# Kernel optimization log

Hardware: AMD Instinct MI355X
Metric: run time of the kernel (lower is better)

## Reference

```python
import math
import jax, jax.numpy as jnp
from jax import lax
import numpy as np

D_MODEL = 1024
BATCH = 32
SEQ = 256
DEPTH = 4
DEC_BATCH = 2
DEC_SEQ = 4096
PAST_LEN = 512

GRID_W = 64
EPS = 1e-6
Q_BLOCK = 128
ROPE_BASE = 10000.0

CHUNK = 128
SG_WIDTH = 512
SG_GROUPS = 8
SG_GROUP_DIM = SG_WIDTH // SG_GROUPS
DIFF_HEADS = 4
DIFF_HEAD_DIM = 64
DIFF_WIDTH = DIFF_HEADS * 2 * DIFF_HEAD_DIM
NA_HEADS = 8
NA_HEAD_DIM = 64
NA_WIDTH = NA_HEADS * NA_HEAD_DIM
NA_WIN_R = 8
NA_WIN_C = 16
FNET_GROUPS = 4
FNET_WIDTH = D_MODEL
FNET_GROUP_DIM = FNET_WIDTH // FNET_GROUPS

N_BRANCH = 4
IN_SIZES = (SG_WIDTH, SG_WIDTH, SG_WIDTH,
            DIFF_WIDTH, DIFF_WIDTH, DIFF_WIDTH, DIFF_WIDTH,
            NA_WIDTH, NA_WIDTH, NA_WIDTH, NA_WIDTH,
            FNET_WIDTH, N_BRANCH * D_MODEL)
IN_WIDTH = sum(IN_SIZES)
IN_SPLITS = tuple(int(v) for v in np.cumsum(IN_SIZES)[:-1])


def rms_norm(x, g):
    xf = x.astype(jnp.float32)
    y = xf * lax.rsqrt(jnp.mean(xf * xf, axis=-1, keepdims=True) + EPS)
    return (y * g.astype(jnp.float32)).astype(x.dtype)


def axial_rope(x, n_tokens):
    dh = x.shape[-1]
    half = dh // 2
    nf = half // 2
    t = jnp.arange(n_tokens)
    row = (t // GRID_W).astype(jnp.float32)
    col = (t % GRID_W).astype(jnp.float32)
    inv = ROPE_BASE ** (-jnp.arange(nf, dtype=jnp.float32) / nf)

    def rot(xp, pos):
        ang = pos[:, None] * inv[None, :]
        cos = jnp.cos(ang)[None, :, None, None, :]
        sin = jnp.sin(ang)[None, :, None, None, :]
        x1, x2 = xp[..., :nf], xp[..., nf:]
        return jnp.concatenate([x1 * cos - x2 * sin, x2 * cos + x1 * sin], axis=-1)

    xf = x.astype(jnp.float32)
    return jnp.concatenate([rot(xf[..., :half], row), rot(xf[..., half:], col)], axis=-1).astype(x.dtype)


def _query_blocks(q):
    b, sq = q.shape[:2]
    return jnp.moveaxis(q.reshape((b, sq // Q_BLOCK, Q_BLOCK) + q.shape[2:]), 1, 0)


def _merge_blocks(o):
    o = jnp.moveaxis(o, 0, 1)
    return o.reshape((o.shape[0], o.shape[1] * o.shape[2]) + o.shape[3:])


def diff_attention(q, k, v, lam):
    scale = DIFF_HEAD_DIM ** -0.5

    def block(qb):
        s = jnp.einsum('bqhmd,bkhmd->bhmqk', qb, k, preferred_element_type=jnp.float32) * scale
        p = jax.nn.softmax(s, axis=-1)
        a = p[:, :, 0] - lam * p[:, :, 1]
        return jnp.einsum('bhqk,bkhe->bqhe', a.astype(v.dtype), v)

    return _merge_blocks(lax.map(block, _query_blocks(q)))


def context_attention(q, k, v):
    scale = q.shape[-1] ** -0.5

    def block(qb):
        s = jnp.einsum('bqhd,bkhd->bhqk', qb, k, preferred_element_type=jnp.float32) * scale
        p = jax.nn.softmax(s, axis=-1).astype(v.dtype)
        return jnp.einsum('bhqk,bkhd->bqhd', p, v)

    return _merge_blocks(lax.map(block, _query_blocks(q)))


def neighbourhood_attention(q, k, v, ck, cv, rpb):
    b, s, h, dh = q.shape
    rows = s // GRID_W
    kr = min(NA_WIN_R, rows)
    scale = dh ** -0.5
    r = jnp.arange(rows)
    r0 = jnp.clip(r - kr // 2, 0, rows - kr)
    row_idx = r0[:, None] + jnp.arange(kr)[None, :]
    c = jnp.arange(GRID_W)
    c0 = jnp.clip(c - NA_WIN_C // 2, 0, GRID_W - NA_WIN_C)
    in_win = (c[None, :] >= c0[:, None]) & (c[None, :] < c0[:, None] + NA_WIN_C)

    qg = q.reshape(b, rows, GRID_W, h, dh)
    kg = k.reshape(b, rows, GRID_W, h, dh)[:, row_idx]
    vg = v.reshape(b, rows, GRID_W, h, dh)[:, row_idx]

    s_loc = jnp.einsum('brqhd,brjkhd->brhqjk', qg, kg, preferred_element_type=jnp.float32) * scale
    dr = row_idx - r[:, None]
    dc = jnp.clip(c[None, :] - c[:, None], -(NA_WIN_C - 1), NA_WIN_C - 1)
    bias = rpb[:, dr[:, :, None, None] + NA_WIN_R - 1, dc[None, None] + NA_WIN_C - 1]
    bias = jnp.transpose(bias, (1, 0, 3, 2, 4)).astype(jnp.float32)
    s_loc = jnp.where(in_win[None, None, None, :, None, :], s_loc + bias[None], -jnp.inf)
    s_loc = s_loc.reshape(b, rows, h, GRID_W, kr * GRID_W)

    s_ctx = jnp.einsum('brqhd,bkhd->brhqk', qg, ck, preferred_element_type=jnp.float32) * scale
    p = jax.nn.softmax(jnp.concatenate([s_loc, s_ctx], axis=-1), axis=-1).astype(v.dtype)
    p_loc = p[..., :kr * GRID_W].reshape(b, rows, h, GRID_W, kr, GRID_W)
    p_ctx = p[..., kr * GRID_W:]
    out = (jnp.einsum('brhqjk,brjkhd->brqhd', p_loc, vg)
           + jnp.einsum('brhqk,bkhd->brqhd', p_ctx, cv))
    return out.reshape(b, s, h, dh)


def spatial_gating(u, v, g_v, w_s, b_s):
    b, l, _ = v.shape
    vn = rms_norm(v, g_v).reshape(b, l // CHUNK, CHUNK, SG_GROUPS, SG_GROUP_DIM)
    s = jnp.einsum('gpq,bnqgc->bnpgc', w_s, vn) + b_s.T[None, None, :, :, None]
    return u * s.reshape(b, l, SG_WIDTH)


def fourier_mix(h):
    b, l, _ = h.shape
    hg = h.astype(jnp.float32).reshape(b, l, FNET_GROUPS, FNET_GROUP_DIM)
    f = jnp.fft.fft2(hg, axes=(1, 3), norm='ortho').real
    return f.reshape(b, l, FNET_WIDTH).astype(h.dtype)


def trunk_layer(x, cond, l, lp, ctx):
    (w_mod, b_mod, g_pre, g_post, w_in, sg_norm_g, sg_w, sg_b, lq1, lk1, lq2, lk2, subln_g, rpb,
     p_sg, p_diff, p_na, p_fnet, w_o) = lp
    b, s, _ = x.shape
    shift, scale, gate = jnp.split(jax.nn.silu(cond) @ w_mod + b_mod, 3, axis=-1)
    h = rms_norm(x, g_pre) * (1 + scale) + shift
    (sg_u, sg_v, sg_gate, dq, dk, dv, d_gate, nq, nk, nv, n_gate, f_gate, merge) = jnp.split(
        h @ w_in, IN_SPLITS, axis=-1)

    y_sg = spatial_gating(sg_u, sg_v, sg_norm_g, sg_w, sg_b)

    dq = dq.reshape(b, s, DIFF_HEADS, 2, DIFF_HEAD_DIM)
    dk = dk.reshape(b, s, DIFF_HEADS, 2, DIFF_HEAD_DIM)
    dv = dv.reshape(b, s, DIFF_HEADS, 2 * DIFF_HEAD_DIM)
    nq = nq.reshape(b, s, NA_HEADS, NA_HEAD_DIM)
    nk = nk.reshape(b, s, NA_HEADS, NA_HEAD_DIM)
    nv = nv.reshape(b, s, NA_HEADS, NA_HEAD_DIM)
    lam_init = 0.8 - 0.6 * math.exp(-0.3 * l)
    lam = (jnp.exp(jnp.sum(lq1.astype(jnp.float32) * lk1.astype(jnp.float32)))
           - jnp.exp(jnp.sum(lq2.astype(jnp.float32) * lk2.astype(jnp.float32))) + lam_init)

    if ctx is None:
        new_ctx = (dk.reshape(b, s, DIFF_HEADS, 2 * DIFF_HEAD_DIM), dv, nk, nv)
        y_diff = diff_attention(dq, dk, dv, lam)
        y_na = context_attention(nq, nk, nv)
    else:
        ck_d, cv_d, ck_n, cv_n = ctx
        n_ctx = ck_d.shape[1]
        dq = axial_rope(dq, s)
        dk = axial_rope(dk, s)
        k_all = jnp.concatenate([dk, ck_d.reshape(b, n_ctx, DIFF_HEADS, 2, DIFF_HEAD_DIM)], axis=1)
        v_all = jnp.concatenate([dv, cv_d], axis=1)
        y_diff = diff_attention(dq, k_all, v_all, lam)
        y_na = neighbourhood_attention(nq, nk, nv, ck_n, cv_n, rpb)
        new_ctx = None

    y_diff = (rms_norm(y_diff, subln_g) * (1 - lam_init)).reshape(b, s, DIFF_WIDTH)
    y_na = y_na.reshape(b, s, NA_WIDTH)
    y_f = fourier_mix(h)

    g = jax.nn.sigmoid(merge.reshape(b, s, N_BRANCH, D_MODEL))
    mixed = (g[..., 0, :] * ((y_sg * jax.nn.silu(sg_gate)) @ p_sg)
             + g[..., 1, :] * ((y_diff * jax.nn.silu(d_gate)) @ p_diff)
             + g[..., 2, :] * ((y_na * jax.nn.silu(n_gate)) @ p_na)
             + g[..., 3, :] * ((y_f * jax.nn.silu(f_gate)) @ p_fnet))
    out = rms_norm(mixed @ w_o, g_post)
    return x + gate * out, new_ctx


def setup_inputs(seed: int = 0) -> dict:
    key = jax.random.key(seed)
    ks = jax.random.split(key, 32)
    D = D_MODEL

    def nrm(k, shape, s):
        return jax.random.normal(k, shape, jnp.float32) * s

    return {
        "x_prompt": nrm(ks[0], (BATCH, SEQ, D), 1.0),
        "x_sample": nrm(ks[1], (DEC_BATCH, DEC_SEQ, D), 1.0),
        "cache_diff_k": nrm(ks[2], (DEC_BATCH, DEPTH, PAST_LEN, DIFF_HEADS, 2 * DIFF_HEAD_DIM), 1.0),
        "cache_diff_v": nrm(ks[3], (DEC_BATCH, DEPTH, PAST_LEN, DIFF_HEADS, 2 * DIFF_HEAD_DIM), 1.0),
        "cache_na_k": nrm(ks[4], (DEC_BATCH, DEPTH, PAST_LEN, NA_HEADS, NA_HEAD_DIM), 1.0),
        "cache_na_v": nrm(ks[5], (DEC_BATCH, DEPTH, PAST_LEN, NA_HEADS, NA_HEAD_DIM), 1.0),
        "c": nrm(ks[6], (DEC_BATCH, D), 1.0),
        "c_ctx": nrm(ks[7], (D,), 1.0),
        "w_mod": nrm(ks[8], (DEPTH, D, 3 * D), 0.5 * D ** -0.5),
        "b_mod": nrm(ks[9], (DEPTH, 3 * D), 0.02),
        "g_pre": 1.0 + nrm(ks[10], (DEPTH, D), 0.02),
        "g_post": 1.0 + nrm(ks[11], (DEPTH, D), 0.02),
        "w_in": nrm(ks[12], (DEPTH, D, IN_WIDTH), D ** -0.5),
        "sg_norm_g": 1.0 + nrm(ks[13], (DEPTH, SG_WIDTH), 0.02),
        "sg_w": nrm(ks[14], (DEPTH, SG_GROUPS, CHUNK, CHUNK), CHUNK ** -0.5),
        "sg_b": 1.0 + nrm(ks[15], (DEPTH, SG_GROUPS, CHUNK), 0.1),
        "diff_lam_q1": nrm(ks[16], (DEPTH, DIFF_HEAD_DIM), 0.1),
        "diff_lam_k1": nrm(ks[17], (DEPTH, DIFF_HEAD_DIM), 0.1),
        "diff_lam_q2": nrm(ks[18], (DEPTH, DIFF_HEAD_DIM), 0.1),
        "diff_lam_k2": nrm(ks[19], (DEPTH, DIFF_HEAD_DIM), 0.1),
        "diff_subln_g": 1.0 + nrm(ks[20], (DEPTH, 2 * DIFF_HEAD_DIM), 0.02),
        "na_rpb": nrm(ks[21], (DEPTH, NA_HEADS, 2 * NA_WIN_R - 1, 2 * NA_WIN_C - 1), 0.02),
        "w_proj_sg": nrm(ks[22], (DEPTH, SG_WIDTH, D), SG_WIDTH ** -0.5),
        "w_proj_diff": nrm(ks[23], (DEPTH, DIFF_WIDTH, D), DIFF_WIDTH ** -0.5),
        "w_proj_na": nrm(ks[24], (DEPTH, NA_WIDTH, D), NA_WIDTH ** -0.5),
        "w_proj_fnet": nrm(ks[25], (DEPTH, FNET_WIDTH, D), FNET_WIDTH ** -0.5),
        "w_out": nrm(ks[26], (DEPTH, D, D), D ** -0.5),
    }


def reference(x_prompt, x_sample, cache_diff_k, cache_diff_v, cache_na_k, cache_na_v, c, c_ctx,
              w_mod, b_mod, g_pre, g_post, w_in, sg_norm_g, sg_w, sg_b,
              diff_lam_q1, diff_lam_k1, diff_lam_q2, diff_lam_k2, diff_subln_g, na_rpb,
              w_proj_sg, w_proj_diff, w_proj_na, w_proj_fnet, w_out):
    y_p = x_prompt
    y_s = x_sample
    cond_s = c[:, None, :]
    dk_list, dv_list, nk_list, nv_list = [], [], [], []
    for l in range(DEPTH):
        lp = (w_mod[l], b_mod[l], g_pre[l], g_post[l], w_in[l], sg_norm_g[l], sg_w[l], sg_b[l],
              diff_lam_q1[l], diff_lam_k1[l], diff_lam_q2[l], diff_lam_k2[l], diff_subln_g[l], na_rpb[l],
              w_proj_sg[l], w_proj_diff[l], w_proj_na[l], w_proj_fnet[l], w_out[l])
        y_p, (ndk, ndv, nnk, nnv) = trunk_layer(y_p, c_ctx, l, lp, None)
        dk_list.append(ndk)
        dv_list.append(ndv)
        nk_list.append(nnk)
        nv_list.append(nnv)
        y_s, _ = trunk_layer(y_s, cond_s, l, lp,
# ... rest of the reference not shown
```

## Files before the change

kernel.hip:

```cpp
#include <hip/hip_runtime.h>
#include <hip/hip_cooperative_groups.h>
#include <cstdio>
#include <cstdint>
namespace cg = cooperative_groups;

#define LAS __attribute__((address_space(3)))
typedef unsigned short bf16_t;
typedef short bf16x8 __attribute__((ext_vector_type(8)));
typedef short s16x4 __attribute__((ext_vector_type(4)));
typedef float f32x4 __attribute__((ext_vector_type(4)));
typedef float f32x16 __attribute__((ext_vector_type(16)));
typedef unsigned u32x4 __attribute__((ext_vector_type(4)));
typedef unsigned u32x2 __attribute__((ext_vector_type(2)));

constexpr int DM = 1024, TOK = 16384, TCTX = 8192, NIN = 10752, LDACT = 4160, LDY = 2560;
constexpr int GF_TILES = 20, GF_TILE = 65536;
constexpr int A_SGU = 0, A_SGG = 512, A_DQ = 1024, A_DK = 1536, A_DG = 2048, A_NQ = 2560, A_NK = 3072, A_NG = 3584, A_FG = 4096, A_MG = 5120;
constexpr int Y_SG = 0, Y_D = 512, Y_NA = 1024, Y_F = 1536;
constexpr float EPSN = 1e-6f;
constexpr float QSCALE = 0.125f * 1.4426950408889634f;
constexpr float LOG2E = 1.4426950408889634f;
constexpr int NTHR = 512;
constexpr int LDS_BYTES = 155648;

// ... 312 lines not shown
#pragma unroll
        for (int ai = 0; ai < 2; ++ai)
#pragma unroll
            for (int m = 0; m < 4; ++m) {
                const int rt = ai * 128 + wr * 64 + m * 16 + fr;
                float* prow = PF + ((size_t)part * 8192 + (size_t)b * 4096 + (size_t)u.pm * 256 + rt) * 1024 + u.pn * 256 + wc * 32 + 8 * fq;
#pragma unroll
                for (int bj = 0; bj < 2; ++bj) { *(f32x4*)(prow + bj * 128) = acc[ai][bj][m][0]; *(f32x4*)(prow + bj * 128 + 4) = acc[ai][bj][m][1]; }
            }
    }
};
struct EpiMix {
    static constexpr bool HOOK = true;
    const bf16_t* ACT; bf16_t* MIXB;
    __device__ __forceinline__ bool want(int t) const { return t == 8 || t == 16 || t == 24; }
    __device__ __forceinline__ void hook(f32x4 (&acc)[2][2][4][2], const Unit& u, int t, int wr, int wc, int fr, int fq) const {
        const int b = (t >> 3) - 1;
        unsigned r0 = (unsigned)u.pm * 256 + wr * 64 + fr, cq = wc * 32 + 8 * fq; int lane_ = fr + 16 * fq;
        asm volatile("" : "+v"(r0), "+v"(cq), "+v"(lane_));
        const bf16_t* gp = ACT + (size_t)(u.pm * GF_TILES + 4 + b * 4 + u.pn) * GF_TILE;
        (void)r0; (void)cq;
        u32x4 ga[2][2][2], gb[2][2][2];
#define MIX_LD(buf, ai, mp) do { _Pragma("unroll") for (int mm = 0; mm < 2; ++mm) _Pragma("unroll") for (int bj = 0; bj < 2; ++bj) { \
            const bf16_t* p = gp + gf_off(wr, wc, ai, (mp) * 2 + mm, bj, lane_); ga[buf][mm][bj] = *(const u32x4*)p; gb[buf][mm][bj] = *(const u32x4*)(p + 4 * GF_TILE); } } while (0)
#define MIX_AP(buf, ai, mp) do { _Pragma("unroll") for (int mm = 0; mm < 2; ++mm) _Pragma("unroll") for (int bj = 0; bj < 2; ++bj) { \
            const u32x4 a = ga[buf][mm][bj], d = gb[buf][mm][bj]; f32x4& v0 = acc[ai][bj][(mp) * 2 + mm][0]; f32x4& v1 = acc[ai][bj][(mp) * 2 + mm][1]; \
            v0[0] *= bflo(d.x) * __builtin_amdgcn_rcpf(bflo(a.x)); v0[1] *= bfhi(d.x) * __builtin_amdgcn_rcpf(bfhi(a.x)); \
            v0[2] *= bflo(d.y) * __builtin_amdgcn_rcpf(bflo(a.y)); v0[3] *= bfhi(d.y) * __builtin_amdgcn_rcpf(bfhi(a.y)); \
            v1[0] *= bflo(d.z) * __builtin_amdgcn_rcpf(bflo(a.z)); v1[1] *= bfhi(d.z) * __builtin_amdgcn_rcpf(bfhi(a.z)); \
            v1[2] *= bflo(d.w) * __builtin_amdgcn_rcpf(bflo(a.w)); v1[3] *= bfhi(d.w) * __builtin_amdgcn_rcpf(bfhi(a.w)); } } while (0)
        MIX_LD(0, 0, 0); MIX_LD(1, 0, 1);
        MIX_AP(0, 0, 0); asm volatile("" ::: "memory"); MIX_LD(0, 1, 0);
        MIX_AP(1, 0, 1); asm volatile("" ::: "memory"); MIX_LD(1, 1, 1);
        MIX_AP(0, 1, 0); MIX_AP(1, 1, 1);
        asm volatile("" ::: "memory");
#undef MIX_LD
#undef MIX_AP
    }
    __device__ __forceinline__ void operator()(EPI_ARGS) const {
        const unsigned r0 = (unsigned)u.pm * 256 + wr * 64 + fr;
        const unsigned c0 = u.pn * 256 + wc * 32 + 8 * fq;
        const bf16_t* gp = ACT + (size_t)(u.pm * GF_TILES + 4 + 12 + u.pn) * GF_TILE;
#pragma unroll
        for (int ai = 0; ai < 2; ++ai) {
            u32x4 ga[4][2];
#pragma unroll
            for (int m = 0; m < 4; ++m)
#pragma unroll
                for (int bj = 0; bj < 2; ++bj) ga[m][bj] = *(const u32x4*)(gp + gf_off(wr, wc, ai, m, bj, fr + 16 * fq));
#pragma unroll
            for (int m = 0; m < 4; ++m)
#pragma unroll
                for (int bj = 0; bj < 2; ++bj) { const f32x4 v0 = acc[ai][bj][m][0], v1 = acc[ai][bj][m][1]; const u32x4 a = ga[m][bj];
#define RC_(x) __builtin_amdgcn_rcpf(x)
                    u32x4 w; w.x = pk2(v0[0] * RC_(bflo(a.x)), v0[1] * RC_(bfhi(a.x))); w.y = pk2(v0[2] * RC_(bflo(a.y)), v0[3] * RC_(bfhi(a.y)));
                    w.z = pk2(v1[0] * RC_(bflo(a.z)), v1[1] * RC_(bfhi(a.z))); w.w = pk2(v1[2] * RC_(bflo(a.w)), v1[3] * RC_(bfhi(a.w)));
#undef RC_
                    *(u32x4*)(MIXB + (size_t)(r0 + ai * 128 + m * 16) * 1024 + c0 + bj * 128) = w; }
        }
    }
};
struct EpiOut {
    static constexpr bool HOOK = false;
    bf16_t* O;
    __device__ __forceinline__ void operator()(EPI_ARGS) const {
#pragma unroll
        for (int ai = 0; ai < 2; ++ai)
#pragma unroll
            for (int m = 0; m < 4; ++m) {
                const int rt = ai * 128 + wr * 64 + m * 16 + fr;
                bf16_t* orow = O + ((size_t)u.pm * 256 + rt) * 1024 + u.pn * 256 + wc * 32 + 8 * fq;
#pragma unroll
                for (int bj = 0; bj < 2; ++bj) { const f32x4 v0 = acc[ai][bj][m][0], v1 = acc[ai][bj][m][1];
                    u32x4 w; w.x = pk2(v0[0], v0[1]); w.y = pk2(v0[2], v0[3]); w.z = pk2(v1[0], v1[1]); w.w = pk2(v1[2], v1[3]);
                    *(u32x4*)(orow + bj * 128) = w; }
            }
    }
};

struct KVSrc { const bf16_t* k0; int ldk0; const bf16_t* v0; int ldv0; int n0; const bf16_t* k1; int ldk1; const bf16_t* v1; int ldv1; };

#define MFMA32(a, b, c) __builtin_amdgcn_mfma_f32_32x32x16_bf16((a), (b), (c), 0, 0, 0)

template <int DV, int KW, int MODE>
__device__ __forceinline__ void attn_core(LAS unsigned char* lds, const bf16_t* qrow, const KVSrc& S, int nT, int kcol, int vrow,
                                          const LAS float* rpbh, int dr0, int qc, f32x16 (&o)[DV / 32], float& lsum) {
    constexpr int KS = KW + 8, VS = 72, NCH = KW / 64;
    constexpr int KBYTES = 64 * KS * 2, VBYTES = KW * VS * 2, STAGE = KBYTES + VBYTES;
    static_assert(2 * STAGE <= 144 * 1024, "attention LDS");
    const int tid = ltid(), lane = tid & 63, r32 = lane & 31, hi = lane >> 5;
    u32x4 kr[NCH], vr[NCH];
#define A_GLOAD(t) do { const bf16_t* kp_; const bf16_t* vp_; int lk_, lv_; \
        if ((t) < S.n0) { kp_ = S.k0 + (size_t)(t) * 64 * S.ldk0; lk_ = S.ldk0; vp_ = S.v0 + (size_t)(t) * 64; lv_ = S.ldv0; } \
        else { kp_ = S.k1 + (size_t)((t) - S.n0) * 64 * S.ldk1; lk_ = S.ldk1; vp_ = S.v1 + (size_t)((t) - S.n0) * 64; lv_ = S.ldv1; } \
        _Pragma("unroll") for (int c_ = 0; c_ < NCH; ++c_) { const int id_ = tid + NTHR * c_; \
            kr[c_] = *(const u32x4*)(kp_ + (size_t)(id_ / (KW / 8)) * lk_ + (id_ % (KW / 8)) * 8); \
            vr[c_] = *(const u32x4*)(vp_ + (size_t)(id_ >> 3) * lv_ + (id_ & 7) * 8); } } while (0)
#define A_LSTORE(buf) do { LAS bf16_t* kt_ = (LAS bf16_t*)(lds + (buf) * STAGE); LAS bf16_t* vt_ = (LAS bf16_t*)(lds + (buf) * STAGE + KBYTES); \
        _Pragma("unroll") for (int c_ = 0; c_ < NCH; ++c_) { const int id_ = tid + NTHR * c_; \
            *(LAS u32x4*)(kt_ + (id_ / (KW / 8)) * KS + (id_ % (KW / 8)) * 8) = kr[c_]; \
            { LAS bf16_t* vd_ = vt_ + (id_ >> 3) * VS + 16 * ((id_ & 7) >> 1) + 4 * (id_ & 1); \
              *(LAS u32x2*)vd_ = (u32x2){vr[c_].x, vr[c_].y}; *(LAS u32x2*)(vd_ + 8) = (u32x2){vr[c_].z, vr[c_].w}; } } } while (0)
    bf16x8 qf[4];
#pragma unroll
    for (int d0 = 0; d0 < 4; ++d0) qf[d0] = *(const bf16x8*)(qrow + d0 * 16 + hi * 8);
    float mrun = 0.f; lsum = 0.f;
    f32x16 negm;
#pragma unroll
    for (int j = 0; j < 16; ++j) negm[j] = 0.f;
#pragma unroll
    for (int b = 0; b < DV / 32; ++b)
#pragma unroll
        for (int j = 0; j < 16; ++j) o[b][j] = 0.f;
    A_GLOAD(0); A_LSTORE(0); if (nT > 1) A_GLOAD(1); __syncthreads();
    for (int t = 0; t < nT; ++t) {
        const int buf = t & 1;
        if (t + 1 < nT) A_LSTORE(buf ^ 1);
        if (t + 2 < nT) A_GLOAD(t + 2);
        const LAS bf16_t* Kt = (const LAS bf16_t*)(lds + buf * STAGE);
        const LAS bf16_t* Vt = (const LAS bf16_t*)(lds + buf * STAGE + KBYTES);
        f32x16 p0, p1;
#pragma unroll
        for (int d0 = 0; d0 < 4; ++d0) {
            const bf16x8 a0 = *(const LAS bf16x8*)(Kt + r32 * KS + kcol + d0 * 16 + hi * 8);
            const bf16x8 a1 = *(const LAS bf16x8*)(Kt + (32 + r32) * KS + kcol + d0 * 16 + hi * 8);
            if (d0 == 0) { p0 = MFMA32(a0, qf[0], negm); p1 = MFMA32(a1, qf[0], negm); }
            else { p0 = MFMA32(a0, qf[d0], p0); p1 = MFMA32(a1, qf[d0], p1); }
        }
        if (MODE == 2 && t < 8) {
            const int c0 = min(max(qc - 8, 0), 48);
            const LAS float* rb = rpbh + (dr0 + t + 7) * 31 + 15 - qc;
#pragma unroll
            for (int j = 0; j < 16; ++j) { const int kc = crow(j, hi);
                p0[j] = (kc >= c0 && kc < c0 + 16) ? p0[j] + rb[kc] : -INFINITY;
                const int kc1 = kc + 32;
                p1[j] = (kc1 >= c0 && kc1 < c0 + 16) ? p1[j] + rb[kc1] : -INFINITY; }
        }
        float ma = __builtin_fmaxf(__builtin_fmaxf(p0[0], p0[1]), p1[0]), mb = __builtin_fmaxf(__builtin_fmaxf(p0[2], p0[3]), p1[1]);
        ma = __builtin_fmaxf(__builtin_fmaxf(ma, p1[2]), p1[3]);
#pragma unroll
        for (int j = 4; j < 16; j += 4) { ma = __builtin_fmaxf(__builtin_fmaxf(ma, p0[j]), p0[j + 1]); mb = __builtin_fmaxf(__builtin_fmaxf(mb, p0[j + 2]), p0[j + 3]);
            ma = __builtin_fmaxf(__builtin_fmaxf(ma, p1[j]), p1[j + 1]); mb = __builtin_fmaxf(__builtin_fmaxf(mb, p1[j + 2]), p1[j + 3]); }
        float mx = __builtin_fmaxf(ma, mb);
        { auto rr_ = __builtin_amdgcn_permlane32_swap(__float_as_uint(mx), __float_as_uint(mx), false, false); mx = fmaxf(__uint_as_float(rr_[0]), __uint_as_float(rr_[1])); }
        if (t == 0 || __any(mx > 6.0f)) {
            const float dl = (t == 0) ? mx : __builtin_fmaxf(mx, 0.f);
            mrun += dl;
#pragma unroll
            for (int j = 0; j < 16; ++j) { p0[j] -= dl; p1[j] -= dl; }
            if (t > 0) { const float f = fexp2(-dl); lsum *= f;
#pragma unroll
                for (int b = 0; b < DV / 32; ++b)
#pragma unroll
                    for (int j = 0; j < 16; ++j) o[b][j] *= f; }
#pragma unroll
            for (int j = 0; j < 16; ++j) negm[j] = -mrun;
        }
        f32x2_t sa = {0.f, 0.f}, sb = {0.f, 0.f};
#pragma unroll
        for (int j = 0; j < 16; j += 2) { p0[j] = fexp2(p0[j]); p0[j + 1] = fexp2(p0[j + 1]); p1[j] = fexp2(p1[j]); p1[j + 1] = fexp2(p1[j + 1]);
            sa += (f32x2_t){p0[j], p0[j + 1]}; sb += (f32x2_t){p1[j], p1[j + 1]}; }
        sa += sb; lsum += sa[0] + sa[1];
        bf16x8 pf[2][2];
#pragma unroll
        for (int s = 0; s < 2; ++s) {
            u32x4 w0, w1;
            w0.x = pk2(p0[8 * s + 0], p0[8 * s + 1]); w0.y = pk2(p0[8 * s + 2], p0[8 * s + 3]); w0.z = pk2(p0[8 * s + 4], p0[8 * s + 5]); w0.w = pk2(p0[8 * s + 6], p0[8 * s + 7]);
            w1.x = pk2(p1[8 * s + 0], p1[8 * s + 1]); w1.y = pk2(p1[8 * s + 2], p1[8 * s + 3]); w1.z = pk2(p1[8 * s + 4], p1[8 * s + 5]); w1.w = pk2(p1[8 * s + 6], p1[8 * s + 7]);
            pf[0][s] = __builtin_bit_cast(bf16x8, w0); pf[1][s] = __builtin_bit_cast(bf16x8, w1);
        }
#pragma unroll
        for (int b = 0; b < DV / 32; ++b) {
            const LAS bf16_t* vp = Vt + (vrow + 32 * b + r32) * VS + 8 * hi;
#pragma unroll
            for (int kh = 0; kh < 2; ++kh)
#pragma unroll
                for (int s = 0; s < 2; ++s) {
                    const bf16x8 va = *(const LAS bf16x8*)(vp + 32 * kh + 16 * s);
                    o[b] = MFMA32(va, pf[kh][s], o[b]);
                }
        }
        __syncthreads();
    }
#undef A_GLOAD
#undef A_LSTORE
}

__device__ __forceinline__ void attn_store64(const f32x16 (&o)[2], float lsum, const bf16_t* gate, bf16_t* yout, int hi) {
    const float l = lsum + __shfl_xor(lsum, 32); const float inv = __builtin_amdgcn_rcpf(l);
    u32x2 gt[2][4];
#pragma unroll
    for (int b = 0; b < 2; ++b)
#pragma unroll
        for (int g = 0; g < 4; ++g) gt[b][g] = *(const u32x2*)(gate + 32 * b + 8 * g + 4 * hi);
#pragma unroll
    for (int b = 0; b < 2; ++b)
#pragma unroll
        for (int g = 0; g < 4; ++g) { const int dv = 32 * b + 8 * g + 4 * hi; const u32x2 q = gt[b][g];
            u32x2 w; w.x = pk2(o[b][4 * g] * inv * siluf_(bflo(q.x)), o[b][4 * g + 1] * inv * siluf_(bfhi(q.x)));
            w.y = pk2(o[b][4 * g + 2] * inv * siluf_(bflo(q.y)), o[b][4 * g + 3] * inv * siluf_(bfhi(q.y)));
            *(u32x2*)(yout + dv) = w; }
}

__device__ __forceinline__ void diff_unit(LAS unsigned char* lds, const bf16_t* ACT, bf16_t* YCAT, const KVSrc& S, int nT, size_t tok0, int h,
                                          float lam, float lam_init, const float* subln) {
    const int tid = ltid(), wid = __builtin_amdgcn_readfirstlane(tid >> 6), lane = tid & 63, r32 = lane & 31, hi = lane >> 5;
    const int map = wid >> 2, qs = wid & 3;
    const size_t tok = tok0 + qs * 32 + r32;
    f32x16 o[4]; float lsum;
    attn_core<128, 128, 0>(lds, ACT + tok * LDACT + A_DQ + h * 128 + map * 64, S, nT, map * 64, 0, nullptr, 0, 0, o, lsum);
    const float l = lsum + __shfl_xor(lsum, 32); const float inv = __builtin_amdgcn_rcpf(l);
    LAS float* X = (LAS float*)lds;
    if (map == 1) {
#pragma unroll
        for (int b = 0; b < 4; ++b)
#pragma unroll
            for (int j = 0; j < 16; ++j) X[((qs * 64) + b * 16 + j) * 64 + lane] = o[b][j] * inv;
    }
    __syncthreads();
    if (map == 0) {
        float ssq = 0.f;
#pragma unroll
        for (int b = 0; b < 4; ++b)
#pragma unroll
            for (int j = 0; j < 16; ++j) { const float d = o[b][j] * inv - lam * X[((qs * 64) + b * 16 + j) * 64 + lane]; o[b][j] = d; ssq += d * d; }
        ssq += __shfl_xor(ssq, 32);
        const float rs = rsqrtf(ssq * (1.0f / 128.0f) + EPSN) * (1.0f - lam_init);
        const bf16_t* gate = ACT + tok * LDACT + A_DG + h * 128;
        bf16_t* yout = YCAT + tok * LDY + Y_D + h * 128;
        u32x2 gt[4][4];
#pragma unroll
        for (int b = 0; b < 4; ++b)
#pragma unroll
            for (int g = 0; g < 4; ++g) gt[b][g] = *(const u32x2*)(gate + 32 * b + 8 * g + 4 * hi);
#pragma unroll
        for (int b = 0; b < 4; ++b)
#pragma unroll
            for (int g = 0; g < 4; ++g) { const int dv = 32 * b + 8 * g + 4 * hi;
                const u32x2 q = gt[b][g]; const f32x4 sg = *(const f32x4*)(subln + dv);
                u32x2 w; w.x = pk2(o[b][4 * g] * rs * sg[0] * siluf_(bflo(q.x)), o[b][4 * g + 1] * rs * sg[1] * siluf_(bfhi(q.x)));
                w.y = pk2(o[b][4 * g + 2] * rs * sg[2] * siluf_(bflo(q.y)), o[b][4 * g + 3] * rs * sg[3] * siluf_(bfhi(q.y)));
                *(u32x2*)(yout + dv) = w; }
    }
    __syncthreads();
}

__device__ __forceinline__ void spatial_unit(LAS unsigned char* lds, int chunk, const bf16_t* ACT, const bf16_t* SGVT, const bf16_t* SGW,
                                             const float* sgb, const float* sgng, bf16_t* YCAT) {
    const int tid = ltid(), wid = __builtin_amdgcn_readfirstlane(tid >> 6), lane = tid & 63, r32 = lane & 31, hi = lane >> 5;
    LAS float* part = (LAS float*)lds;
    LAS float* rr = part + 512;
    const size_t t0 = (size_t)chunk * 128;
    { const int tk = tid & 127, cq = tid >> 7; float s = 0.f;
#pragma unroll 16
      for (int c = cq * 128; c < cq * 128 + 128; ++c) { const float v = bf2f(SGVT[(size_t)c * TOK + t0 + tk]); s += v * v; }
      part[cq * 128 + tk] = s; }
    __syncthreads();
    if (tid < 128) rr[tid] = rsqrtf((part[tid] + part[128 + tid] + part[256 + tid] + part[384 + tid]) * (1.0f / 512.0f) + EPSN);
    __syncthreads();
    const int g = wid;
    const bf16_t* Wg = SGW + (size_t)g * 128 * 128;
#pragma unroll 1
    for (int cb = 0; cb < 2; ++cb) {
        bf16x8 vb[8];
        const unsigned c = g * 64 + cb * 32 + r32;
#pragma unroll
        for (int s = 0; s < 8; ++s) {
            const f32x4 r0 = *(const LAS f32x4*)(rr + 16 * s + 8 * hi), r1 = *(const LAS f32x4*)(rr + 16 * s + 8 * hi + 4);
            const u32x4 raw = *(const u32x4*)(SGVT + (size_t)c * TOK + t0 + 16 * s + 8 * hi);
            u32x4 w; w.x = pk2(bflo(raw.x) * r0[0], bfhi(raw.x) * r0[1]); w.y = pk2(bflo(raw.y) * r0[2], bfhi(raw.y) * r0[3]);
            w.z = pk2(bflo(raw.z) * r1[0], bfhi(raw.z) * r1[1]); w.w = pk2(bflo(raw.w) * r1[2], bfhi(raw.w) * r1[3]);
            vb[s] = __builtin_bit_cast(bf16x8, w);
        }
        const float gn = sgng[c];
#pragma unroll 1
        for (int pb = 0; pb < 4; ++pb) {
            f32x16 a0;
#pragma unroll
            for (int j = 0; j < 16; ++j) a0[j] = 0.f;
#pragma unroll
            for (int s = 0; s < 8; ++s) {
                const bf16x8 wa = *(const bf16x8*)(Wg + (unsigned)((pb * 32 + r32) * 128 + 16 * s + 8 * hi));
                a0 = MFMA32(wa, vb[s], a0);
            }
            unsigned short uu[16], gg[16]; float bb[16];
#pragma unroll
            for (int j = 0; j < 16; ++j) { const int p = pb * 32 + crow(j, hi); const unsigned tok = (unsigned)t0 + p;
                uu[j] = ACT[tok * (unsigned)LDACT + A_SGU + c]; gg[j] = ACT[tok * (unsigned)LDACT + A_SGG + c]; bb[j] = sgb[g * 128 + p]; }
#pragma unroll
            for (int j = 0; j < 16; ++j) { const int p = pb * 32 + crow(j, hi); const unsigned tok = (unsigned)t0 + p;
                const float sv = a0[j] * gn + bb[j];
                YCAT[tok * (unsigned)LDY + Y_SG + c] = (bf16_t)f2bf(bf2f(uu[j]) * sv * siluf_(bf2f(gg[j]))); }
        }
// ... 241 lines not shown
    }
    __syncthreads();
}

#ifndef REP_P2
#define REP_P2 1
#endif
#ifndef REP_DFT
#define REP_DFT 1
#endif
#ifndef REP_DL
#define REP_DL 1
#endif
#ifndef REP_AR
#define REP_AR 1
#endif
#ifndef REP_P4
#define REP_P4 1
#endif
#ifndef REP_P5
#define REP_P5 1
#endif
#ifndef REP_CONV
#define REP_CONV 1
#endif

struct EpiC { static constexpr bool HOOK = false; EpiCdft e; __device__ __forceinline__ void operator()(EPI_ARGS) const { Unit v = u; v.pm = u.x * 2 + u.pm; e(acc, v, wr, wc, fr, fq); } };
__device__ __forceinline__ void phase2(int l, LAS unsigned char* lds) {
    KPARAMS;
    unsigned char* ws = lws(P); const int G = gridDim.x, bid = lbid();
    bf16_t* WIN = (bf16_t*)(ws + WS_WIN); bf16_t* HB = (bf16_t*)(ws + WS_R1); bf16_t* ACT = (bf16_t*)(ws + WS_ACT); bf16_t* XT = (bf16_t*)(ws + WS_R3);
#pragma unroll 1
    for (int step = 0; step < 3; ++step) {
        const int which = (bid >= (G >> 1)) ? (step == 0 ? 2 : step - 1) : step;
        if (which == 0) {
            Job J{HB, WIN, 1024, 1024, 1024, 64, 36, 1, G, bid, 256L * 1024, 0, 0, 0, 256L * 1024, 0, 1};
            EpiIn E{ACT, P.out + (size_t)1 * 16777216, P.out + (size_t)3 * 16777216, (const float*)(ws + WS_ROPE), l, (bf16_t*)(ws + WS_GF)};
            pg8::gemm_phase(lds, J, E);
        } else if (which == 1) {
            Job J{WIN + (size_t)9216 * 1024, HB, 1024, 1024, 1024, 6, 64, 1, G, bid, 256L * 1024, 0, 0, 0, 256L * 1024, 0, 0};
            EpiInT E{XT, P.out + (size_t)2 * 16777216, P.out + (size_t)4 * 16777216, l};
            pg8::gemm_phase(lds, J, E);
        } else {
            const int hG = G >> 1;
            if (bid >= hG) {
            Job J{(const bf16_t*)(ws + WS_CS256), HB, 256, 1024, 256, 2, 64, 4, hG, bid - hG, 256L * 256, 0, 0, 0, 256L * 1024, 256, 0};
            EpiC E{{(bf16_t*)(ws + WS_R2), (bf16_t*)(ws + WS_R2 + 32 * MiB)}};
            pg8::gemm_phase(lds, J, E);
            }
        }
    }
}

__device__ __forceinline__ void phase3_dft(int l, LAS unsigned char* lds) {
    KPARAMS;
    unsigned char* ws = lws(P); const int G = gridDim.x, bid = lbid(), hG = G >> 1;
    if (bid < hG) {
        Job J{(const bf16_t*)(ws + WS_CSL), (const bf16_t*)(ws + WS_R2 + 32 * MiB), 8192, 8192, 8192, 16, 4, 2, hG, bid, 256L * 8192, 0, 0, 0, 256L * 8192, 1024L * 8192, 0};
        EpiPdftCtx E{(const bf16_t*)(ws + WS_GF), (bf16_t*)(ws + WS_YCAT), TCTX, 4096};
        pg8::gemm_phase(lds, J, E);
    } else {
        Job J{(const bf16_t*)(ws + WS_CSP256), (const bf16_t*)(ws + WS_R2), 512, 512, 512, 1, 4, 32, G - hG, bid - hG, 0, 0, 0, 0, 256L * 512, 1024L * 512, 0};
        EpiPdftCtx E{(const bf16_t*)(ws + WS_GF), (bf16_t*)(ws + WS_YCAT), 0, 256};
        pg8::gemm_phase(lds, J, E);
    }
}

__device__ __forceinline__ void na_unit(int l, int id, LAS unsigned char* lds) {
    KPARAMS;
    unsigned char* ws = lws(P);
    const bf16_t* ACT = (const bf16_t*)(ws + WS_ACT); const bf16_t* XT = (const bf16_t*)(ws + WS_R3); bf16_t* YCAT = (bf16_t*)(ws + WS_YCAT);
    const int tid = ltid(), wid = __builtin_amdgcn_readfirstlane(tid >> 6), lane = tid & 63, r32 = lane & 31, hi = lane >> 5;
        const int xc = id & 7, jj = id >> 3, b = xc >> 2, hg = (xc >> 1) & 1, r = (xc & 1) * 32 + jj;
        const int r0 = min(max(r - 4, 0), 56);
        const size_t base = TCTX + (size_t)b * 4096;
        KVSrc S{ACT + (base + (size_t)r0 * 64) * LDACT + A_NK + hg * 256, LDACT, XT + (size_t)(1024 + hg * 256) * TOK + base + (size_t)r0 * 64, TOK, 8,
                (const bf16_t*)(ws + WS_CNK) + ((size_t)(b * 4 + l) * 512) * 512 + hg * 256, 512, (const bf16_t*)(ws + WS_CNVT) + ((size_t)(b * 4 + l) * 512 + hg * 256) * 512, 512};
        const int hl = wid >> 1, qh = wid & 1, h = hg * 4 + hl, qc = qh * 32 + r32;
        const size_t tok = base + (size_t)r * 64 + qc;
        f32x16 o[2]; float lsum;
        LAS float* rpbl = (LAS float*)(lds + 141312);
        { const float* rsrc = (const float*)(ws + WS_RPB) + (size_t)(l * 8 + hg * 4) * 15 * 31;
          for (int i = tid; i < 4 * 15 * 31; i += NTHR) rpbl[i] = rsrc[i]; }
        attn_core<64, 256, 2>(lds, ACT + tok * LDACT + A_NQ + h * 64, S, 16, hl * 64, hl * 64, rpbl + hl * 15 * 31, r0 - r, qc, o, lsum);
        attn_store64(o, lsum, ACT + tok * LDACT + A_NG + h * 64, YCAT + tok * LDY + Y_NA + h * 64, hi);
}

__device__ __forceinline__ void phase3_attn_a(int l, LAS unsigned char* lds) {
    KPARAMS;
    unsigned char* ws = lws(P); const int G = gridDim.x, bid = lbid();
    const bf16_t* ACT = (const bf16_t*)(ws + WS_ACT); const bf16_t* XT = (const bf16_t*)(ws + WS_R3); bf16_t* YCAT = (bf16_t*)(ws + WS_YCAT);
    const int tid = ltid(), wid = __builtin_amdgcn_readfirstlane(tid >> 6), lane = tid & 63, r32 = lane & 31, hi = lane >> 5;
    const float lam_init = 0.8f - 0.6f * expf(-0.3f * (float)l);
    const float d1 = wave_sum(P.in[I_LQ1][l * 64 + lane] * P.in[I_LK1][l * 64 + lane]);
    const float d2 = wave_sum(P.in[I_LQ2][l * 64 + lane] * P.in[I_LK2][l * 64 + lane]);
    const float lam = expf(d1) - expf(d2) + lam_init;
    const float* subln = P.in[I_SUBLN] + l * 128;
#pragma unroll 1
    for (int rp = 0; rp < REP_AR; ++rp) {
    if (bid >= (G >> 1)) {
#pragma unroll 1
        for (int id = bid - (G >> 1); id < 256; id += G - (G >> 1)) na_unit(l, id, lds);
    }
    for (int id = bid; id < 256; id += G) {
        const int b = id >> 3, h = (id >> 1) & 3, qh = id & 1;
        const size_t base = (size_t)b * 256;
        KVSrc S{ACT + base * LDACT + A_DK + h * 128, LDACT, XT + (size_t)(512 + h * 128) * TOK + base, TOK, 4, nullptr, 0, nullptr, 0};
        diff_unit(lds, ACT, YCAT, S, 4, base + (size_t)qh * 128, h, lam, lam_init, subln);
    }
    for (int id = bid; id < 256; id += G) {
        const int b = id >> 3, h = id & 7;
        const size_t base = (size_t)b * 256;
        KVSrc S{ACT + base * LDACT + A_NK + h * 64, LDACT, XT + (size_t)(1024 + h * 64) * TOK + base, TOK, 4, nullptr, 0, nullptr, 0};
        const size_t tok = base + wid * 32 + r32;
        f32x16 o[2]; float lsum;
        attn_core<64, 64, 0>(lds, ACT + tok * LDACT + A_NQ + h * 64, S, 4, 0, 0, nullptr, 0, 0, o, lsum);
        attn_store64(o, lsum, ACT + tok * LDACT + A_NG + h * 64, YCAT + tok * LDY + Y_NA + h * 64, hi);
    }
    for (int id = G - 1 - bid; id < 128; id += G)
        spatial_unit(lds, id, ACT, XT, (const bf16_t*)(ws + WS_SGW) + (size_t)l * 8 * 128 * 128, P.in[I_SGB] + l * 1024, P.in[I_SGNG] + l * 512, YCAT);
    }
}

__device__ __forceinline__ void phase3_attn_b(int l, LAS unsigned char* lds) {
    KPARAMS;
    unsigned char* ws = lws(P); const int G = gridDim.x, bid = lbid();
    const bf16_t* ACT = (const bf16_t*)(ws + WS_ACT); const bf16_t* XT = (const bf16_t*)(ws + WS_R3); bf16_t* YCAT = (bf16_t*)(ws + WS_YCAT);
    const int tid = ltid(), wid = __builtin_amdgcn_readfirstlane(tid >> 6), lane = tid & 63, r32 = lane & 31, hi = lane >> 5;
    const float lam_init = 0.8f - 0.6f * expf(-0.3f * (float)l);
    const float d1 = wave_sum(P.in[I_LQ1][l * 64 + lane] * P.in[I_LK1][l * 64 + lane]);
    const float d2 = wave_sum(P.in[I_LQ2][l * 64 + lane] * P.in[I_LK2][l * 64 + lane]);
    const float lam = expf(d1) - expf(d2) + lam_init;
    const float* subln = P.in[I_SUBLN] + l * 128;
#pragma unroll 1
    for (int rp = 0; rp < REP_DL; ++rp)
    for (int id = bid; id < 256; id += G) {
        const int bh = id & 7, qb = id >> 3, b = bh >> 2, h = bh & 3;
        const size_t base = TCTX + (size_t)b * 4096;
        KVSrc S{ACT + base * LDACT + A_DK + h * 128, LDACT, XT + (size_t)(512 + h * 128) * TOK + base, TOK, 64,
                (const bf16_t*)(ws + WS_CDK) + ((size_t)(b * 4 + l) * 512) * 512 + h * 128, 512, (const bf16_t*)(ws + WS_CDVT) + ((size_t)(b * 4 + l) * 512 + h * 128) * 512, 512};
        diff_unit(lds, ACT, YCAT, S, 72, base + (size_t)qb * 128, h, lam, lam_init, subln);
    }
}

__device__ __forceinline__ void phase_mix(LAS unsigned char* lds) {
    KPARAMS;
    unsigned char* ws = lws(P); const int G = gridDim.x, bid = lbid();
    Job J{(const bf16_t*)(ws + WS_YCAT), (const bf16_t*)(ws + WS_WP), LDY, LDY, LDY, 64, 4, 1, G, bid, 256L * LDY, 0, 0, 0, 256L * LDY, 0, 1};
    EpiMix E{(const bf16_t*)(ws + WS_GF), (bf16_t*)(ws + WS_R3)};
    pg8::gemm_phase(lds, J, E);
}

__device__ __forceinline__ void phase5(LAS unsigned char* lds) {
    KPARAMS;
    unsigned char* ws = lws(P); const int G = gridDim.x, bid = lbid();
    Job J{(const bf16_t*)(ws + WS_R3), (const bf16_t*)(ws + WS_WO), 1024, 1024, 1024, 64, 4, 1, G, bid, 256L * 1024, 0, 0, 0, 256L * 1024, 0, 1};
    EpiOut E{(bf16_t*)(ws + WS_ACT)};
    pg8::gemm_phase(lds, J, E);
}

__global__ void __launch_bounds__(NTHR, 2) fwd_megakernel(Params P) {
    extern __shared__ __attribute__((aligned(16))) unsigned char smem[];
    LAS unsigned char* lds = (LAS unsigned char*)smem;
    cg::grid_group grid = cg::this_grid();
    if (threadIdx.x < 16) ((LAS unsigned*)(lds + LDS_BARST))[threadIdx.x] = 0u;
    if (blockIdx.x == 0) { unsigned* bar = (unsigned*)(P.ws + WS_BAR); for (int i = threadIdx.x; i < XCD_BAR_WORDS; i += NTHR) __hip_atomic_store(bar + i, 0u, __ATOMIC_RELAXED, __HIP_MEMORY_SCOPE_AGENT); }
    prologue(lds);
    grid.sync();
    if (threadIdx.x == 0) (void)xb_add((unsigned*)(P.ws + WS_BAR) + XB_XCNT(xb_xcc_id()), 1u);
#pragma unroll 1
    for (int l = 0; l < 4; ++l) {
#pragma unroll 1
        for (int rp = 0; rp < REP_CONV; ++rp) convert_layer_weights(l, lds);
        p1_rows(l);
        gbar(lds);
#pragma unroll 1
        for (int rp = 0; rp < REP_P2; ++rp) phase2(l, lds);
        gbar(lds);
#pragma unroll 1
        for (int rp = 0; rp < REP_DFT; ++rp) phase3_dft(l, lds);
        phase3_attn_a(l, lds);
        phase3_attn_b(l, lds);
        gbar(lds);
#pragma unroll 1
        for (int rp = 0; rp < REP_P4; ++rp) {
        if (rp) gbar(lds);
        phase_mix(lds);
        gbar(lds);
        }
#pragma unroll 1
        for (int rp = 0; rp < REP_P5; ++rp) phase5(lds);
        gbar(lds);
    }
    p1_rows(4);
}

extern "C" void kernel_launch(void* const* d_in, const int* in_sizes, int n_in, void* d_out, int out_size, void* d_ws, size_t ws_size, hipStream_t stream) {
    static int grid = 0;
    if (grid == 0) {
// ... 19 lines not shown
```

Before: 4.296 ms.

## Skew PV matmul by one tile for half the waves using triple-buffered V

Splits K and V LDS staging into separate buffers and adds a third V slot for the diff-attention and context NA calls. Waves 4-7 run the P·V MFMA for the previous tile before the current QK^T, so half the block does softmax while the other half does MFMA. The aim is to spread exp/VALU and MFMA work across waves and raise matrix-unit use. It costs extra LDS, keeps P fragments live across iterations (more registers), and needs a trailing PV plus sync after the loop.

```diff
diff --git a/kernel.hip b/kernel.hip
--- a/kernel.hip
+++ b/kernel.hip
@@ -418,13 +418,15 @@
 
 #define MFMA32(a, b, c) __builtin_amdgcn_mfma_f32_32x32x16_bf16((a), (b), (c), 0, 0, 0)
 
-template <int DV, int KW, int MODE>
+template <int DV, int KW, int MODE, int NVS>
 __device__ __forceinline__ void attn_core(LAS unsigned char* lds, const bf16_t* qrow, const KVSrc& S, int nT, int kcol, int vrow,
                                           const LAS float* rpbh, int dr0, int qc, f32x16 (&o)[DV / 32], float& lsum) {
     constexpr int KS = KW + 8, VS = 72, NCH = KW / 64;
-    constexpr int KBYTES = 64 * KS * 2, VBYTES = KW * VS * 2, STAGE = KBYTES + VBYTES;
-    static_assert(2 * STAGE <= 144 * 1024, "attention LDS");
+    constexpr int KBYTES = 64 * KS * 2, VBYTES = KW * VS * 2;
+    constexpr bool SKEW = (NVS == 3);
+    static_assert(2 * KBYTES + NVS * VBYTES <= 141312, "attention LDS");
     const int tid = ltid(), lane = tid & 63, r32 = lane & 31, hi = lane >> 5;
+    const bool late = SKEW && (__builtin_amdgcn_readfirstlane(tid >> 6) >= 4);
     u32x4 kr[NCH], vr[NCH];
 #define A_GLOAD(t) do { const bf16_t* kp_; const bf16_t* vp_; int lk_, lv_; \
         if ((t) < S.n0) { kp_ = S.k0 + (size_t)(t) * 64 * S.ldk0; lk_ = S.ldk0; vp_ = S.v0 + (size_t)(t) * 64; lv_ = S.ldv0; } \
@@ -432,11 +434,15 @@
         _Pragma("unroll") for (int c_ = 0; c_ < NCH; ++c_) { const int id_ = tid + NTHR * c_; \
             kr[c_] = *(const u32x4*)(kp_ + (size_t)(id_ / (KW / 8)) * lk_ + (id_ % (KW / 8)) * 8); \
             vr[c_] = *(const u32x4*)(vp_ + (size_t)(id_ >> 3) * lv_ + (id_ & 7) * 8); } } while (0)
-#define A_LSTORE(buf) do { LAS bf16_t* kt_ = (LAS bf16_t*)(lds + (buf) * STAGE); LAS bf16_t* vt_ = (LAS bf16_t*)(lds + (buf) * STAGE + KBYTES); \
+#define A_LSTORE(kslot, vslot) do { LAS bf16_t* kt_ = (LAS bf16_t*)(lds + (kslot) * KBYTES); LAS bf16_t* vt_ = (LAS bf16_t*)(lds + 2 * KBYTES + (vslot) * VBYTES); \
         _Pragma("unroll") for (int c_ = 0; c_ < NCH; ++c_) { const int id_ = tid + NTHR * c_; \
             *(LAS u32x4*)(kt_ + (id_ / (KW / 8)) * KS + (id_ % (KW / 8)) * 8) = kr[c_]; \
             { LAS bf16_t* vd_ = vt_ + (id_ >> 3) * VS + 16 * ((id_ & 7) >> 1) + 4 * (id_ & 1); \
               *(LAS u32x2*)vd_ = (u32x2){vr[c_].x, vr[c_].y}; *(LAS u32x2*)(vd_ + 8) = (u32x2){vr[c_].z, vr[c_].w}; } } } while (0)
+#define A_PV(vslot) do { const LAS bf16_t* Vt_ = (const LAS bf16_t*)(lds + 2 * KBYTES + (vslot) * VBYTES); \
+        _Pragma("unroll") for (int b = 0; b < DV / 32; ++b) { const LAS bf16_t* vp = Vt_ + (vrow + 32 * b + r32) * VS + 8 * hi; \
+            _Pragma("unroll") for (int kh = 0; kh < 2; ++kh) _Pragma("unroll") for (int s = 0; s < 2; ++s) { \
+                const bf16x8 va = *(const LAS bf16x8*)(vp + 32 * kh + 16 * s); o[b] = MFMA32(va, pf[kh][s], o[b]); } } } while (0)
     bf16x8 qf[4];
 #pragma unroll
     for (int d0 = 0; d0 < 4; ++d0) qf[d0] = *(const bf16x8*)(qrow + d0 * 16 + hi * 8);
@@ -448,13 +454,19 @@
     for (int b = 0; b < DV / 32; ++b)
 #pragma unroll
         for (int j = 0; j < 16; ++j) o[b][j] = 0.f;
-    A_GLOAD(0); A_LSTORE(0); if (nT > 1) A_GLOAD(1); __syncthreads();
+    bf16x8 pf[2][2];
+#pragma unroll
+    for (int a_ = 0; a_ < 2; ++a_)
+#pragma unroll
+        for (int b_ = 0; b_ < 2; ++b_) pf[a_][b_] = (bf16x8){0, 0, 0, 0, 0, 0, 0, 0};
+    A_GLOAD(0); A_LSTORE(0, 0); if (nT > 1) A_GLOAD(1); __syncthreads();
+    int vprev = 0, vcur = 0, vnext = 1;
     for (int t = 0; t < nT; ++t) {
         const int buf = t & 1;
-        if (t + 1 < nT) A_LSTORE(buf ^ 1);
+        if (t + 1 < nT) A_LSTORE(buf ^ 1, vnext);
         if (t + 2 < nT) A_GLOAD(t + 2);
-        const LAS bf16_t* Kt = (const LAS bf16_t*)(lds + buf * STAGE);
-        const LAS bf16_t* Vt = (const LAS bf16_t*)(lds + buf * STAGE + KBYTES);
+        if (late && t > 0) A_PV(vprev);
+        const LAS bf16_t* Kt = (const LAS bf16_t*)(lds + buf * KBYTES);
         f32x16 p0, p1;
 #pragma unroll
         for (int d0 = 0; d0 < 4; ++d0) {
@@ -497,7 +509,6 @@
         for (int j = 0; j < 16; j += 2) { p0[j] = fexp2(p0[j]); p0[j + 1] = fexp2(p0[j + 1]); p1[j] = fexp2(p1[j]); p1[j + 1] = fexp2(p1[j + 1]);
             sa += (f32x2_t){p0[j], p0[j + 1]}; sb += (f32x2_t){p1[j], p1[j + 1]}; }
         sa += sb; lsum += sa[0] + sa[1];
-        bf16x8 pf[2][2];
 #pragma unroll
         for (int s = 0; s < 2; ++s) {
             u32x4 w0, w1;
@@ -505,19 +516,12 @@
             w1.x = pk2(p1[8 * s + 0], p1[8 * s + 1]); w1.y = pk2(p1[8 * s + 2], p1[8 * s + 3]); w1.z = pk2(p1[8 * s + 4], p1[8 * s + 5]); w1.w = pk2(p1[8 * s + 6], p1[8 * s + 7]);
             pf[0][s] = __builtin_bit_cast(bf16x8, w0); pf[1][s] = __builtin_bit_cast(bf16x8, w1);
         }
-#pragma unroll
-        for (int b = 0; b < DV / 32; ++b) {
-            const LAS bf16_t* vp = Vt + (vrow + 32 * b + r32) * VS + 8 * hi;
-#pragma unroll
-            for (int kh = 0; kh < 2; ++kh)
-#pragma unroll
-                for (int s = 0; s < 2; ++s) {
-                    const bf16x8 va = *(const LAS bf16x8*)(vp + 32 * kh + 16 * s);
-                    o[b] = MFMA32(va, pf[kh][s], o[b]);
-                }
-        }
+        if (!late) A_PV(vcur);
         __syncthreads();
-    }
+        vprev = vcur; vcur = vnext; vnext = (vnext + 1 == NVS) ? 0 : vnext + 1;
+    }
+    if (SKEW) { if (late) A_PV(vprev); __syncthreads(); }
+#undef A_PV
 #undef A_GLOAD
 #undef A_LSTORE
 }
@@ -544,7 +548,7 @@
     const int map = wid >> 2, qs = wid & 3;
     const size_t tok = tok0 + qs * 32 + r32;
     f32x16 o[4]; float lsum;
-    attn_core<128, 128, 0>(lds, ACT + tok * LDACT + A_DQ + h * 128 + map * 64, S, nT, map * 64, 0, nullptr, 0, 0, o, lsum);
+    attn_core<128, 128, 0, 3>(lds, ACT + tok * LDACT + A_DQ + h * 128 + map * 64, S, nT, map * 64, 0, nullptr, 0, 0, o, lsum);
     const float l = lsum + __shfl_xor(lsum, 32); const float inv = __builtin_amdgcn_rcpf(l);
     LAS float* X = (LAS float*)lds;
     if (map == 1) {
@@ -952,7 +956,7 @@
         LAS float* rpbl = (LAS float*)(lds + 141312);
         { const float* rsrc = (const float*)(ws + WS_RPB) + (size_t)(l * 8 + hg * 4) * 15 * 31;
           for (int i = tid; i < 4 * 15 * 31; i += NTHR) rpbl[i] = rsrc[i]; }
-        attn_core<64, 256, 2>(lds, ACT + tok * LDACT + A_NQ + h * 64, S, 16, hl * 64, hl * 64, rpbl + hl * 15 * 31, r0 - r, qc, o, lsum);
+        attn_core<64, 256, 2, 2>(lds, ACT + tok * LDACT + A_NQ + h * 64, S, 16, hl * 64, hl * 64, rpbl + hl * 15 * 31, r0 - r, qc, o, lsum);
         attn_store64(o, lsum, ACT + tok * LDACT + A_NG + h * 64, YCAT + tok * LDY + Y_NA + h * 64, hi);
 }
 
@@ -984,7 +988,7 @@
         KVSrc S{ACT + base * LDACT + A_NK + h * 64, LDACT, XT + (size_t)(1024 + h * 64) * TOK + base, TOK, 4, nullptr, 0, nullptr, 0};
         const size_t tok = base + wid * 32 + r32;
         f32x16 o[2]; float lsum;
-        attn_core<64, 64, 0>(lds, ACT + tok * LDACT + A_NQ + h * 64, S, 4, 0, 0, nullptr, 0, 0, o, lsum);
+        attn_core<64, 64, 0, 3>(lds, ACT + tok * LDACT + A_NQ + h * 64, S, 4, 0, 0, nullptr, 0, 0, o, lsum);
         attn_store64(o, lsum, ACT + tok * LDACT + A_NG + h * 64, YCAT + tok * LDY + Y_NA + h * 64, hi);
     }
     for (int id = G - 1 - bid; id < 128; id += G)
```

New measurement: 4.281 ms. Within noise of the previous version (-0.4%).
